# Kernel optimization log

Measured on AMD Instinct MI355X. Metric: run time of the kernel, lower is better.

## Reference

```python
import jax, jax.numpy as jnp
from jax import lax
import numpy as np

D_MODEL = 1024
BATCH = 8
SEQ = 2048
DEPTH = 4

MEM_LEN = 256
MIX_WIDTH = D_MODEL
HGRN_WIDTH = MIX_WIDTH // 2
MLSTM_WIDTH = MIX_WIDTH - HGRN_WIDTH
HGRN_HEADS = 4
MLSTM_HEADS = 4
MLSTM_HEAD_DIM = MLSTM_WIDTH // MLSTM_HEADS
CONV_WIDTH = 5
XATTN_HEADS = 4
XATTN_HEAD_DIM = D_MODEL // XATTN_HEADS
D_FF = 4 * D_MODEL
CHUNK = 64
NORM_EPS = 1e-6
MLSTM_FGATE_BIAS = 3.0
IN_SPLITS = (HGRN_WIDTH, HGRN_WIDTH, HGRN_WIDTH, HGRN_WIDTH, HGRN_WIDTH,
             MLSTM_WIDTH, MLSTM_WIDTH, MLSTM_WIDTH, MLSTM_WIDTH,
             MLSTM_HEADS, MLSTM_HEADS, MLSTM_HEADS, MLSTM_HEADS)
D_IN = 5 * HGRN_WIDTH + 4 * MLSTM_WIDTH + 4 * MLSTM_HEADS


def rmsnorm(x, g):
    x32 = x.astype(jnp.float32)
    y = x32 * lax.rsqrt(jnp.mean(x32 * x32, axis=-1, keepdims=True) + NORM_EPS)
    return (y * g.astype(jnp.float32)).astype(x.dtype)


def head_rmsnorm(h, g, n_heads):
    b, s, w = h.shape
    h32 = h.astype(jnp.float32).reshape(b, s, n_heads, w // n_heads)
    h32 = h32 * lax.rsqrt(jnp.mean(h32 * h32, axis=-1, keepdims=True) + NORM_EPS)
    return (h32.reshape(b, s, w) * g.astype(jnp.float32)).astype(h.dtype)


def split_cols(t, sizes):
    idx = np.cumsum(np.array(sizes))[:-1].tolist()
    return jnp.split(t, idx, axis=-1)


def to_heads(t, n_heads):
    b, s, w = t.shape
    return t.reshape(b, s, n_heads, w // n_heads).transpose(0, 2, 1, 3)


def from_heads(t):
    b, h, s, d = t.shape
    return t.transpose(0, 2, 1, 3).reshape(b, s, h * d)


def to_chunks(t):
    b, h, s = t.shape[:3]
    t = t.reshape(b, h, s // CHUNK, CHUNK, *t.shape[3:])
    return jnp.moveaxis(t, 2, 0)


def from_chunks(t):
    t = jnp.moveaxis(t, 0, 2)
    b, h, n, c = t.shape[:4]
    return t.reshape(b, h, n * c, *t.shape[4:])


def flip_seq(t):
    return jnp.flip(t, axis=2)


def hgrn2_scan(q, k, v, log_f):
    b, h, _, dk = q.shape
    dv = v.shape[-1]
    tril = jnp.tril(jnp.ones((CHUNK, CHUNK), dtype=bool))

    def step(state, xs):
        qc, kc, vc, lfc = xs
        cum = jnp.cumsum(lfc, axis=-2)
        o_inter = jnp.einsum('bhtd,bhde->bhte', qc * jnp.exp(cum), state)
        diff = cum[:, :, :, None, :] - cum[:, :, None, :, :]
        decay = jnp.exp(jnp.where(tril[:, :, None], diff, -jnp.inf))
        scores = jnp.einsum('bhtd,bhsd,bhtsd->bhts', qc, kc, decay)
        o_intra = jnp.einsum('bhts,bhse->bhte', scores, vc)
        cum_last = cum[:, :, -1:, :]
        k_dec = kc * jnp.exp(cum_last - cum)
        state = (jnp.exp(cum_last[:, :, 0, :])[..., None] * state
                 + jnp.einsum('bhsd,bhse->bhde', k_dec, vc))
        return state, o_inter + o_intra

    s0 = jnp.zeros((b, h, dk, dv), jnp.float32)
    xs = tuple(to_chunks(t.astype(jnp.float32)) for t in (q, k, v, log_f))
    _, o = lax.scan(step, s0, xs)
    return from_chunks(o)


def mlstm_scan(q, k, v, ig, log_fg):
    b, h, _, d = q.shape
    tril = jnp.tril(jnp.ones((CHUNK, CHUNK), dtype=bool))

    def step(carry, xs):
        c_st, n_st, m = carry
        qc, kc, vc, igc, lfc = xs
        cum = jnp.cumsum(lfc, axis=-1)
        log_d = cum[..., :, None] - cum[..., None, :] + igc[..., None, :]
        log_d = jnp.where(tril, log_d, -jnp.inf)
        log_inter = cum + m[..., None]
        m_t = jnp.maximum(jnp.max(log_d, axis=-1), log_inter)
        d_mat = jnp.exp(log_d - m_t[..., None])
        w_inter = jnp.exp(log_inter - m_t)
        scores = jnp.einsum('bhtd,bhsd->bhts', qc, kc) * d_mat
        num = (jnp.einsum('bhts,bhse->bhte', scores, vc)
               + w_inter[..., None] * jnp.einsum('bhtd,bhde->bhte', qc, c_st))
        den = jnp.sum(scores, axis=-1) + w_inter * jnp.einsum('bhtd,bhd->bht', qc, n_st)
        h_out = num / jnp.maximum(jnp.abs(den), jnp.exp(-m_t))[..., None]
        cum_last = cum[..., -1]
        log_w = cum_last[..., None] - cum + igc
        m_new = jnp.maximum(cum_last + m, jnp.max(log_w, axis=-1))
        carry_w = jnp.exp(cum_last + m - m_new)
        k_w = kc * jnp.exp(log_w - m_new[..., None])[..., None]
        c_st = carry_w[..., None, None] * c_st + jnp.einsum('bhsd,bhse->bhde', k_w, vc)
        n_st = carry_w[..., None] * n_st + jnp.sum(k_w, axis=-2)
        return (c_st, n_st, m_new), h_out

    init = (jnp.zeros((b, h, d, d), jnp.float32),
            jnp.zeros((b, h, d), jnp.float32),
            jnp.zeros((b, h), jnp.float32))
    xs = tuple(to_chunks(t.astype(jnp.float32)) for t in (q, k, v, ig, log_fg))
    _, hs = lax.scan(step, init, xs)
    return from_chunks(hs)


def layer_lower_bounds(logits):
    p = jax.nn.softmax(logits.astype(jnp.float32), axis=1)
    c = jnp.cumsum(p, axis=1)
    return c - c[:, :1]


def lower_bounded_log_forget(z, lb):
    z = z.astype(jnp.float32)
    return jnp.logaddexp(jnp.log(lb), jnp.log1p(-lb) + jax.nn.log_sigmoid(z))


def centred_dwconv(x, w, b):
    y = lax.conv_general_dilated(
        x, w[:, None, :], window_strides=(1,),
        padding=[(CONV_WIDTH // 2, CONV_WIDTH // 2)],
        dimension_numbers=('NWC', 'WIO', 'NWC'),
        feature_group_count=x.shape[-1])
    return y + b


def token_mixer(xn, w_in, b_in, lb_fwd, lb_bwd, conv_w, conv_b, hgrn_g, mlstm_g, w_out):
    proj = xn @ w_in + b_in
    (h_q, h_f_fwd, h_f_bwd, h_i, h_g,
     m_q, m_k, m_v, m_o,
     m_ig_fwd, m_ig_bwd, m_fg_fwd, m_fg_bwd) = split_cols(proj, IN_SPLITS)

    q_h = to_heads(jax.nn.silu(h_q), HGRN_HEADS)
    v_h = to_heads(h_i, HGRN_HEADS)
    lf_fwd = to_heads(lower_bounded_log_forget(h_f_fwd, lb_fwd), HGRN_HEADS)
    lf_bwd = to_heads(lower_bounded_log_forget(h_f_bwd, lb_bwd), HGRN_HEADS)
    k_fwd = -jnp.expm1(lf_fwd)
    k_bwd = -jnp.expm1(lf_bwd)
    o_h = (hgrn2_scan(q_h, k_fwd, v_h, lf_fwd)
           + flip_seq(hgrn2_scan(flip_seq(q_h), flip_seq(k_bwd), flip_seq(v_h), flip_seq(lf_bwd))))
    hgrn_out = head_rmsnorm(from_heads(o_h).astype(xn.dtype), hgrn_g, HGRN_HEADS) * jax.nn.silu(h_g)

    qk = jax.nn.silu(centred_dwconv(jnp.concatenate([m_q, m_k], axis=-1), conv_w, conv_b))
    m_q, m_k = jnp.split(qk, 2, axis=-1)
    q_m = to_heads(m_q, MLSTM_HEADS)
    k_m = to_heads(m_k, MLSTM_HEADS) * (MLSTM_HEAD_DIM ** -0.5)
    v_m = to_heads(m_v, MLSTM_HEADS)
    ig_fwd = jnp.swapaxes(m_ig_fwd, 1, 2).astype(jnp.float32)
    ig_bwd = jnp.swapaxes(m_ig_bwd, 1, 2).astype(jnp.float32)
    lfg_fwd = jax.nn.log_sigmoid(jnp.swapaxes(m_fg_fwd, 1, 2).astype(jnp.float32))
    lfg_bwd = jax.nn.log_sigmoid(jnp.swapaxes(m_fg_bwd, 1, 2).astype(jnp.float32))
    h_m = (mlstm_scan(q_m, k_m, v_m, ig_fwd, lfg_fwd)
           + flip_seq(mlstm_scan(flip_seq(q_m), flip_seq(k_m), flip_seq(v_m),
                                 flip_seq(ig_bwd), flip_seq(lfg_bwd))))
    mlstm_out = head_rmsnorm(from_heads(h_m).astype(xn.dtype), mlstm_g, MLSTM_HEADS) * jax.nn.sigmoid(m_o)

    return jnp.concatenate([hgrn_out, mlstm_out], axis=-1) @ w_out


def cross_attention(xn, memn, w_q, w_kv, w_o):
    b, s, _ = xn.shape
    q = (xn @ w_q).reshape(b, s, XATTN_HEADS, XATTN_HEAD_DIM)
    k, v = jnp.split(memn @ w_kv, 2, axis=-1)
    k = k.reshape(b, -1, XATTN_HEADS, XATTN_HEAD_DIM)
    v = v.reshape(b, -1, XATTN_HEADS, XATTN_HEAD_DIM)
    scores = jnp.einsum('bqhd,bkhd->bhqk', q, k).astype(jnp.float32) * (XATTN_HEAD_DIM ** -0.5)
    p = jax.nn.softmax(scores, axis=-1).astype(v.dtype)
    o = jnp.einsum('bhqk,bkhd->bqhd', p, v).reshape(b, s, D_MODEL)
    return o @ w_o


def squared_relu_mlp(xn, w_up, w_down):
    return jnp.square(jax.nn.relu(xn @ w_up)) @ w_down


def setup_inputs(seed: int = 0) -> dict:
    key = jax.random.key(seed)
    ks = jax.random.split(key, 20)

    def nrm(k, shape, scale):
        return jax.random.normal(k, shape, jnp.float32) * scale

    def gain(k, shape):
        return 1.0 + 0.05 * jax.random.normal(k, shape, jnp.float32)

    fgate_offset = jnp.concatenate([jnp.zeros((D_IN - 2 * MLSTM_HEADS,), jnp.float32),
                                    jnp.full((2 * MLSTM_HEADS,), MLSTM_FGATE_BIAS, jnp.float32)])
    return {
        "x": nrm(ks[0], (BATCH, SEQ, D_MODEL), 1.0),
        "mem": nrm(ks[1], (BATCH, MEM_LEN, D_MODEL), 1.0),
        "norm_mix": gain(ks[2], (DEPTH, D_MODEL)),
        "norm_xattn": gain(ks[3], (DEPTH, D_MODEL)),
        "norm_mem": gain(ks[4], (DEPTH, D_MODEL)),
        "norm_mlp": gain(ks[5], (DEPTH, D_MODEL)),
        "norm_final": gain(ks[6], (D_MODEL,)),
        "w_in": nrm(ks[7], (DEPTH, D_MODEL, D_IN), D_MODEL ** -0.5),
        "b_in": nrm(ks[8], (DEPTH, D_IN), 0.02) + fgate_offset,
        "hgrn_lb_logits": nrm(ks[9], (2, DEPTH, HGRN_WIDTH), 0.5),
        "hgrn_norm": gain(ks[10], (DEPTH, HGRN_WIDTH)),
        "mlstm_conv_w": nrm(ks[11], (DEPTH, CONV_WIDTH, 2 * MLSTM_WIDTH), CONV_WIDTH ** -0.5),
        "mlstm_conv_b": nrm(ks[12], (DEPTH, 2 * MLSTM_WIDTH), 0.02),
        "mlstm_norm": gain(ks[13], (DEPTH, MLSTM_WIDTH)),
        "w_out": nrm(ks[14], (DEPTH, MIX_WIDTH, D_MODEL), MIX_WIDTH ** -0.5),
        "w_xq": nrm(ks[15], (DEPTH, D_MODEL, D_MODEL), D_MODEL ** -0.5),
        "w_xkv": nrm(ks[16], (DEPTH, D_MODEL, 2 * D_MODEL), D_MODEL ** -0.5),
        "w_xo": nrm(ks[17], (DEPTH, D_MODEL, D_MODEL), D_MODEL ** -0.5),
        "w_up": nrm(ks[18], (DEPTH, D_MODEL, D_FF), D_MODEL ** -0.5),
        "w_down": nrm(ks[19], (DEPTH, D_FF, D_MODEL), D_FF ** -0.5),
    }


def reference(x, mem, norm_mix, norm_xattn, norm_mem, norm_mlp, norm_final, w_in, b_in,
              hgrn_lb_logits, hgrn_norm, mlstm_conv_w, mlstm_conv_b, mlstm_norm, w_out,
              w_xq, w_xkv, w_xo, w_up, w_down):
    lb = layer_lower_bounds(hgrn_lb_logits)
    for l in range(DEPTH):
        x = x + token_mixer(rmsnorm(x, norm_mix[l]), w_in[l], b_in[l], lb[0, l], lb[1, l],
                            mlstm_conv_w[l], mlstm_conv_b[l], hgrn_norm[l], mlstm_norm[l], w_out[l])
        x = x + cross_attention(rmsnorm(x, norm_xattn[l]), rmsnorm(mem, norm_mem[l]),
                                w_xq[l], w_xkv[l], w_xo[l])
        x = x + squared_relu_mlp(rmsnorm(x, norm_mlp[l]), w_up[l], w_down[l])
    return rmsnorm(x, norm_final)
```

## Files before the change

### kernel.hip

```cpp
#include <hip/hip_runtime.h>
#include <cstdio>
#include <cstdint>
namespace pg8 {
#define PG8_LAS __attribute__((address_space(3)))
typedef unsigned short bf16_t;
typedef short bf16x8 __attribute__((ext_vector_type(8)));
typedef float f32x4 __attribute__((ext_vector_type(4)));
typedef float f32x2 __attribute__((ext_vector_type(2)));
typedef unsigned u32x4 __attribute__((ext_vector_type(4)));
constexpr int WCS = 64, BJS = 32;
constexpr int BM = 256, BK = 64, HALF = 128, HTB = HALF * BK * 2  , STAGE_BYTES = 8 * HTB, NXCD = 8, WGM = 8;

__host__ __device__ __forceinline__ int lds_byte(int r, int c) { const int st = (r >> 4) * 2 + (c >> 5), rr = r & 15, cc = c & 31, ob = rr * 64 + cc * 2; return st * 1024 + (ob ^ (((ob >> 9) & 1) << 5)); }
__host__ __device__ __forceinline__ void stage_rc(int b, int& R, int& C) { const int st = b / 1024, sb = b % 1024, swz = sb ^ (((sb >> 9) & 1) << 5); R = (st >> 1) * 16 + swz / 64; C = (st & 1) * 32 + (swz % 64) / 2; }
__host__ __device__ __forceinline__ int perm32(int rho) { const int n = rho >> 4, i = rho & 15; return 8 * (i >> 2) + 4 * n + (i & 3); }

struct Unit { int pm, pn; };
struct Gemm { const bf16_t* A; const bf16_t* Bt; int lda, ldb, K; size_t ajump, am, am8, an3, bn, bm3, bm8; };
__device__ __forceinline__ Gemm plain_gemm(const bf16_t* A, const bf16_t* Bt, int lda, int ldb, int K) { Gemm g; g.A = A; g.Bt = Bt; g.lda = lda; g.ldb = ldb; g.K = K; g.ajump = 0; g.am = (size_t)512 * lda; g.am8 = 0; g.an3 = 0; g.bn = (size_t)512 * ldb; g.bm3 = 0; g.bm8 = 0; return g; }
template <int MODE> __device__ __forceinline__ const char* a_base(const Gemm& g, const Unit& u) { return (const char*)g.A + (size_t)u.pm * g.am + (size_t)(u.pm >> 3) * g.am8 + (size_t)(u.pn & 3) * g.an3; }
template <int MODE> __device__ __forceinline__ const char* b_base(const Gemm& g, const Unit& u) { return (const char*)g.Bt + (size_t)u.pn * g.bn + (size_t)(u.pm & 3) * g.bm3 + (size_t)(u.pm >> 3) * g.bm8; }

struct StaticOrder {
    int nM, nN, nwg, G, c;
// ... 366 lines not shown
#undef PG8_LDB
#undef PG8_MMA
#undef PG8_WAIT_V
#undef PG8_WAIT_L
#undef PG8_BAR
#undef PG8_SCHED
}
}

constexpr int NWAVES = 8, NTHREADS = 512;
constexpr int DM = 1024, NB = 8, SEQ = 2048, DEPTH = 4, MEMLEN = 256, DIN = 4624, DINP = 4864, DFF = 4096;
constexpr int M = NB * SEQ;
constexpr int MMEM = NB * MEMLEN;

constexpr size_t MiB = 1u << 20;
constexpr size_t WS_CTL = 0, CTL_ZERO_BYTES = 1 * MiB;
constexpr size_t WS_SS = 2 * MiB;
constexpr size_t WS_LB = 3 * MiB;
constexpr size_t WS_W = 4 * MiB;
constexpr size_t WO_IN = 0, WO_OUT = 10 * MiB, WO_XQ = 12 * MiB, WO_XO = 14 * MiB, WO_UP = 16 * MiB, WO_DOWN = 24 * MiB;
constexpr size_t WS_KX = 36 * MiB, WS_VT = 52 * MiB;
constexpr size_t WS_XB = 68 * MiB;
constexpr size_t WS_R = 100 * MiB;
constexpr size_t SLAB = pg8::SLAB;
constexpr size_t S_QH = 0, S_VH = 2 * MiB, S_GG = 4 * MiB, S_MQ = 6 * MiB, S_MK = 8 * MiB, S_MV = 10 * MiB, S_MO = 12 * MiB,
                 S_GT = pg8::SL_GT, S_LF = pg8::SL_LF, S_OF = pg8::SL_OF, S_OB = pg8::SL_OB;
constexpr size_t S_P = 0, S_MT = S_MQ, S_NT = S_MK;
constexpr size_t S_H = 0;
constexpr size_t R_END = 8 * SLAB;
constexpr size_t OT_MEMB = 32 * MiB, OT_WKT = 36 * MiB, OT_WVT = 44 * MiB;
constexpr size_t WS_W2 = WS_R + R_END;
constexpr size_t WS_END = WS_W2 + 32 * MiB;
constexpr int CW_BAR = 4096;
constexpr int RING_BYTES = 131072, LDSCTL_OFF = 133120, MISC_OFF = LDSCTL_OFF + 320, LDS_BYTES = 147456;

#define GAS __attribute__((address_space(1)))
#define LAS __attribute__((address_space(3)))
typedef unsigned short bf16;
typedef unsigned v4u __attribute__((ext_vector_type(4)));
typedef float f32x4 __attribute__((ext_vector_type(4)));
#define LDS_WAIT() asm volatile("s_waitcnt lgkmcnt(0)" ::: "memory")
#define VM_WAIT() asm volatile("s_waitcnt vmcnt(0)" ::: "memory")
__device__ __forceinline__ unsigned f2bf(float f) { unsigned u = __builtin_bit_cast(unsigned, f); return (u + 0x7fffu + ((u >> 16) & 1u)) >> 16; }
__device__ __forceinline__ unsigned pk2(float lo, float hi) { return f2bf(lo) | (f2bf(hi) << 16); }
__device__ __forceinline__ float bf2f(unsigned short b) { return __builtin_bit_cast(float, (unsigned)b << 16); }
__device__ __forceinline__ float bflo(unsigned w) { return __builtin_bit_cast(float, w << 16); }
__device__ __forceinline__ float bfhi(unsigned w) { return __builtin_bit_cast(float, w & 0xffff0000u); }

#define XB_TMO      128
#define XB_XCNT(j)  (256  + 64 * (j))
#define XB_XSUB(j)  (1280 + 64 * (j))
#define XB_XGEN(j)  (2304 + 64 * (j))
#define XB_TOP      3328
#define XB_TOPGEN   3392
#define XCD_BAR_WORDS 3456
#define XB_LFLAG(j) (3456 + 64 * (j))
#define XB_SPIN_CAP (1u << 18)

__device__ __forceinline__ unsigned xb_ld(unsigned* p)              { return __hip_atomic_load(p, __ATOMIC_RELAXED, __HIP_MEMORY_SCOPE_AGENT); }
__device__ __forceinline__ unsigned xb_add(unsigned* p, unsigned v) { return __hip_atomic_fetch_add(p, v, __ATOMIC_RELAXED, __HIP_MEMORY_SCOPE_AGENT); }
__device__ __forceinline__ unsigned xb_xcc_id() { return (unsigned)__builtin_amdgcn_s_getreg((3 << 11) | 20) & 0xFu; }
#define XB_SPIN(cond, bar) do { unsigned _sp = 0; while (cond) { __builtin_amdgcn_s_sleep(1); \
    if ((++_sp & 255u) == 0u) { if (xb_ld(&(bar)[XB_TMO])) break; if (_sp > XB_SPIN_CAP) { atomicAdd(&(bar)[XB_TMO], 1u); break; } } } } while (0)

struct XcdBarrier {
    unsigned* bar; unsigned x;
    volatile LAS unsigned* st;
// ... 131 lines not shown
#pragma unroll
          for (int j = 0; j < 4; ++j) { v[j] = xr[64 * j]; s += (v[j][0] * v[j][0] + v[j][1] * v[j][1]) + (v[j][2] * v[j][2] + v[j][3] * v[j][3]); }
          const float rs = 1.0f / sqrtf(wave_sum(s, lane) * (1.0f / DM) + 1e-6f);
          unsigned long long* o8 = (unsigned long long*)(MB + (size_t)m * DM) + lane;
#pragma unroll
          for (int j = 0; j < 4; ++j) o8[64 * j] = (unsigned long long)pk2(v[j][0] * rs, v[j][1] * rs) | ((unsigned long long)pk2(v[j][2] * rs, v[j][3] * rs) << 32); } }
    { float* scr = (float*)(lds + wave * 16384); bf16* WKT = (bf16*)((unsigned char*)a->out + OT_WKT); bf16* WVT = (bf16*)((unsigned char*)a->out + OT_WVT);
      for (int it = gw; it < DEPTH * 2 * 512; it += ngw) { const int l = it >> 10, part = (it >> 9) & 1, r = it & 511;
          transpose_item(a->in[I_WXKV] + (size_t)l * DM * 2048 + part * 1024, 2048, 1024, (part ? WVT : WKT) + (size_t)l * 1024 * DM, DM, a->in[I_NMEM] + l * DM, 1.f, scr, r, 32, lane); } }
    convert_layer(a, 0, lds, gw, ngw, wave, lane);
}
__device__ __forceinline__ void final_phase(KArgs a, int gw, int ngw, int lane) {
    const float* g = a->in[I_NFINAL] + lane * 16; const bf16* XB = (const bf16*)(a->ws + WS_XB);
    f32x4 gg[4];
#pragma unroll
    for (int j = 0; j < 4; ++j) gg[j] = *(const f32x4*)(g + 4 * j);
    for (int m = gw; m < M; m += ngw) { const v4u w0 = *(const v4u*)(XB + (size_t)m * DM + lane * 16), w1 = *(const v4u*)(XB + (size_t)m * DM + lane * 16 + 8);
        float x[16]; float s = 0.f;
#pragma unroll
        for (int j = 0; j < 4; ++j) { x[2 * j] = bflo(w0[j]); x[2 * j + 1] = bfhi(w0[j]); x[8 + 2 * j] = bflo(w1[j]); x[8 + 2 * j + 1] = bfhi(w1[j]); }
#pragma unroll
        for (int j = 0; j < 16; ++j) s += x[j] * x[j];
        const float rs = 1.0f / sqrtf(wave_sum(s, lane) * (1.0f / DM) + 1e-6f);
        f32x4* o = (f32x4*)(a->out + (size_t)m * DM + lane * 16);
#pragma unroll
        for (int j = 0; j < 4; ++j) o[j] = (f32x4){x[4 * j] * rs * gg[j][0], x[4 * j + 1] * rs * gg[j][1], x[4 * j + 2] * rs * gg[j][2], x[4 * j + 3] * rs * gg[j][3]}; }
}
namespace sc {
typedef short bf16x8 __attribute__((ext_vector_type(8)));
typedef float f32x4 __attribute__((ext_vector_type(4)));
typedef float f32x2 __attribute__((ext_vector_type(2)));
typedef unsigned u32x2 __attribute__((ext_vector_type(2)));
constexpr int LQ = 272, LS = 144;
constexpr int O_QS = 0, O_KS = O_QS + 64 * LQ, O_KDT = O_KS + 64 * LQ, O_VT = O_KDT + 128 * LS, O_P = O_VT + 64 * LS, O_ST = O_P + 64 * LS, O_SEG = O_ST + 80 * LQ,
              O_DEC = O_SEG + 4096, O_SCAL = O_DEC + 512, O_NV = O_SCAL + 3072, O_PRE = O_NV + 1024, O_END = O_PRE + 3 * 32 * 64 * 4;
static_assert(O_END <= 131072, "scan LDS map");
#define SC_BAR() do { __builtin_amdgcn_sched_barrier(0); asm volatile("s_waitcnt lgkmcnt(0)" ::: "memory"); __builtin_amdgcn_s_barrier(); asm volatile("" ::: "memory"); __builtin_amdgcn_sched_barrier(0); } while (0)
__device__ __forceinline__ bf16x8 frag(const unsigned char* base, int row, int pitch, int kbyte) { return *(const bf16x8*)(base + row * pitch + kbyte); }
__device__ __forceinline__ unsigned cvt2(float lo, float hi) { return pg8::cvt_pk_bf16(lo, hi); }
typedef _Float16 h2_t __attribute__((ext_vector_type(2)));
__device__ __forceinline__ f32x2 h2f(unsigned w) { return __builtin_convertvector(__builtin_bit_cast(h2_t, w), f32x2); }

constexpr int CW_CONV = 8192;
template <int NF> __device__ __forceinline__ void head_sync(unsigned* cnt, unsigned want, int slot, unsigned n, int mode, int tid, int uni);
__device__ __forceinline__ void mlstm_conv_part(KArgs a, int l, int b, int h, int part, int tid, int uni) {
    const int pair = tid & 127, which = pair >> 6, dp = pair & 63, rr = tid >> 7;
    unsigned char* R = a->ws + WS_R;
    const unsigned* src = (const unsigned*)((const bf16*)(R + (size_t)b * SLAB + (which ? S_MK : S_MQ)) + h * 128);
    unsigned* dst = (unsigned*)((bf16*)((unsigned char*)a->out + (which ? 16 * MiB : 0)) + h * 128) + (size_t)b * SEQ * 256;
    const float* cw = a->in[I_CONVW] + (size_t)l * 5 * 1024 + which * 512 + h * 128 + 2 * dp; const float* cb = a->in[I_CONVB] + (size_t)l * 1024 + which * 512 + h * 128 + 2 * dp;
    f32x2 w[5]; const f32x2 bias = *(const f32x2*)cb; const float sc = which ? 0.08838834764831845f : 1.0f;
#pragma unroll
    for (int j = 0; j < 5; ++j) w[j] = *(const f32x2*)(cw + j * 1024);
    const int t0 = 256 * part + 64 * rr;
    f32x2 x0, x1, x2, x3;
    { const unsigned z = 0u; const unsigned a0 = t0 >= 2 ? src[(size_t)(t0 - 2) * 256 + dp] : z, a1 = t0 >= 1 ? src[(size_t)(t0 - 1) * 256 + dp] : z, a2 = src[(size_t)t0 * 256 + dp], a3 = src[(size_t)(t0 + 1) * 256 + dp];
      x0 = (f32x2){bflo(a0), bfhi(a0)}; x1 = (f32x2){bflo(a1), bfhi(a1)}; x2 = (f32x2){bflo(a2), bfhi(a2)}; x3 = (f32x2){bflo(a3), bfhi(a3)}; }
#pragma unroll 1
    for (int tb = 0; tb < 64; tb += 8) { unsigned raw[8];
#pragma unroll
        for (int i = 0; i < 8; ++i) { const int tn = t0 + tb + i + 2; raw[i] = src[(size_t)(tn < SEQ ? tn : SEQ - 1) * 256 + dp]; }
#pragma unroll
        for (int i = 0; i < 8; ++i) { const int t = t0 + tb + i; const f32x2 x4 = (t + 2 < SEQ) ? (f32x2){bflo(raw[i]), bfhi(raw[i])} : (f32x2){0.f, 0.f};
            const f32x2 y = bias + w[0] * x0 + w[1] * x1 + w[2] * x2 + w[3] * x3 + w[4] * x4;
            dst[(size_t)t * 256 + dp] = cvt2(y.x * pg8::sigm(y.x) * sc, y.y * pg8::sigm(y.y) * sc);
            x0 = x1; x1 = x2; x2 = x3; x3 = x4; } }
    head_sync<8>((unsigned*)(a->ws + WS_CTL) + CW_CONV + 64 * (4 * b + h), 8u * (unsigned)(l + 1), part, (unsigned)(l + 1), 0, tid, uni);
}

// ... 13 lines not shown
        __hip_atomic_fetch_add(cnt, 1u, __ATOMIC_RELAXED, __HIP_MEMORY_SCOPE_AGENT); } unsigned spins = 0;
        if (wait) { while (__hip_atomic_load(cnt, __ATOMIC_RELAXED, __HIP_MEMORY_SCOPE_AGENT) < want) { __builtin_amdgcn_s_sleep(2); if (++spins > (1u << 22)) break; }
            __builtin_amdgcn_fence(__ATOMIC_ACQUIRE, "agent"); asm volatile("s_waitcnt vmcnt(0)" ::: "memory"); } }
    __syncthreads();
}
__device__ __forceinline__ void mix_quarter(KArgs a, int l, int type, int b, int h, int qi, int tid, int uni) {
    head_sync<4>((unsigned*)(a->ws + WS_CTL) + CW_MIX + 64 * (32 * type + 4 * b + h), 4u * (unsigned)(l + 1), qi, (unsigned)(l + 1), 1, tid, uni);
    const int lane = tid & 63, wave = tid >> 6, c16 = (lane & 7) * 16;
    unsigned char* R = a->ws + WS_R;
    unsigned char* SLB = R + (size_t)b * SLAB;
    const bf16* OF = (const bf16*)(SLB + S_OF) + type * 512 + h * 128 + c16; const bf16* OB = (const bf16*)(SLB + S_OB) + type * 512 + h * 128 + c16;
    bf16* GD = (bf16*)(SLB + (type ? S_MO : S_GG)) + h * 128 + c16;
    const float* gn = a->in[type ? I_MNORM : I_HNORM] + l * 512 + h * 128 + c16;
    float g[16];
#pragma unroll
    for (int j = 0; j < 16; ++j) g[j] = gn[j];
#pragma unroll 2
    for (int ps = 0; ps < 8; ++ps) { const size_t m = (size_t)(512 * qi + 64 * ps + 8 * wave + (lane >> 3));
        const v4u f0 = *(const v4u*)(OF + m * 1024), f1 = *(const v4u*)(OF + m * 1024 + 8), b0 = *(const v4u*)(OB + m * 1024), b1 = *(const v4u*)(OB + m * 1024 + 8);
        const v4u g0 = *(const v4u*)(GD + m * 512), g1 = *(const v4u*)(GD + m * 512 + 8);
        float o[16]; float s_ = 0.f;
#pragma unroll
        for (int j = 0; j < 16; ++j) { const unsigned fw = j < 8 ? f0[(j >> 1) & 3] : f1[(j >> 1) & 3], bw = j < 8 ? b0[(j >> 1) & 3] : b1[(j >> 1) & 3];
            o[j] = ((j & 1) ? bfhi(fw) : bflo(fw)) + ((j & 1) ? bfhi(bw) : bflo(bw)); s_ += o[j] * o[j]; }
        s_ += pg8::sx(s_, 1, lane); s_ += pg8::sx(s_, 2, lane); s_ += pg8::sx(s_, 4, lane);
        const float rs = __builtin_amdgcn_rsqf(s_ * (1.0f / 128.0f) + 1e-6f);
        v4u w0, w1;
#pragma unroll
        for (int j = 0; j < 16; j += 2) { const unsigned gw2 = j < 8 ? g0[(j >> 1) & 3] : g1[(j >> 1) & 3];
            const float z0 = bflo(gw2), z1 = bfhi(gw2), s0_ = pg8::sigm(z0), s1_ = pg8::sigm(z1);
            const unsigned pk = cvt2(o[j] * rs * g[j] * (type ? s0_ : z0 * s0_), o[j + 1] * rs * g[j + 1] * (type ? s1_ : z1 * s1_));
            if (j < 8) w0[(j >> 1) & 3] = pk; else w1[(j >> 1) & 3] = pk; }
        *(v4u*)(GD + m * 512) = w0; *(v4u*)(GD + m * 512 + 8) = w1; }
}

template <int TYPE> __device__ __forceinline__ void scan_item(KArgs a, int l, int item, unsigned char* lds, int tid, int uni) {
    const int lane = tid & 63, wave = __builtin_amdgcn_readfirstlane(tid >> 6), fr = lane & 15, fq = lane >> 4;
    const int dir = (item >> 6) & 1, b = (item >> 3) & 7, h = (item >> 1) & 3, half = item & 1;
    unsigned char* R = a->ws + WS_R + (size_t)b * SLAB;
    bf16* OUT = (bf16*)(R + (dir ? S_OB : S_OF)) + TYPE * 512 + h * 128 + half * 64;
    const int dp = lane, rg = wave;
    const int ep = tid & 31, sv = tid >> 5;
    const int rstep = dir ? -1 : 1;
    const int row00 = dir ? SEQ - 1 : 0;
#define SC_RLO(c) (dir ? row00 - ((c) * 64 + 63) : row00 + (c) * 64)
#define SC_LR(p) (dir ? 63 - (p) : (p))
    unsigned lfh[2][8], qv[2][8], kv[2][8], vv[2][4];
    const unsigned* Qb = (const unsigned*)((const bf16*)(TYPE == 0 ? R + S_QH : (unsigned char*)a->out + (size_t)b * SEQ * 1024) + h * 128);
    const unsigned* Kb = (const unsigned*)((const bf16*)((unsigned char*)a->out + 16 * MiB + (size_t)b * SEQ * 1024) + h * 128);
    const unsigned* Vb = (const unsigned*)((const bf16*)(R + (TYPE == 0 ? S_VH : S_MV)) + h * 128 + half * 64);
    const unsigned* Lb = (const unsigned*)((const unsigned short*)(R + S_LF) + (size_t)dir * SEQ * 512 + h * 128);
    const float* GT = (const float*)(R + S_GT) + dir * 4 + h;
    const unsigned voffv = (unsigned)(SC_LR(4 * sv) * 256 + ep);
    const unsigned voffg = (unsigned)(SC_LR(lane) * 16);
#define SC_LOAD(c, u) do { long rlo_ = SC_RLO(c); asm volatile("" : "+s"(rlo_));     \
        if (TYPE == 0) { _Pragma("unroll") for (int i = 0; i < 8; ++i) { const long r = (rlo_ + SC_LR(8 * rg + i)) * 256; lfh[u][i] = Lb[r + dp]; qv[u][i] = Qb[r + dp]; } } \
        else { _Pragma("unroll") for (int i = 0; i < 8; ++i) { const long r = (rlo_ + SC_LR(8 * rg + i)) * 256; qv[u][i] = Qb[r + dp]; kv[u][i] = Kb[r + dp]; } \
        } \
        _Pragma("unroll") for (int i = 0; i < 4; ++i) { const unsigned vo_ = voffv + (unsigned)(rstep * i * 256); vv[u][i] = Vb[rlo_ * 256 + vo_]; } } while (0)
    f32x4 Sacc[4], Sx = (f32x4){0.f, 0.f, 0.f, 0.f};
#pragma unroll
    for (int et = 0; et < 4; ++et) Sacc[et] = (f32x4){0.f, 0.f, 0.f, 0.f};
    bf16x8 ONES; { const short o_ = (fr & 3) == 0 ? (short)0x3F80 : (short)0; ONES = (bf16x8){o_, o_, o_, o_, o_, o_, o_, o_}; }
    float m_prev = 0.f;
    for (int i = tid; i < 80 * LQ / 4; i += NTHREADS) ((unsigned*)(lds + O_ST))[i] = 0u;
    f32x2* SEG = (f32x2*)(lds + O_SEG); float* DEC = (float*)(lds + O_DEC); float* SCL = (float*)(lds + O_SCAL);
    float* PRE = (float*)(lds + O_PRE);
    if (TYPE == 1) {
        for (int cc = wave; cc < SEQ / 64; cc += NWAVES) { const long rl = SC_RLO(cc); const float gi_ = GT[rl * 16 + voffg], gf_ = GT[rl * 16 + voffg + 8];
            float cum = gf_;
#pragma unroll
            for (int o = 1; o < 64; o <<= 1) { const float t_ = pg8::sx_up(cum, o, lane); if (lane >= o) cum += t_; }
            const float bb = gi_ - cum; float pm = bb;
#pragma unroll
            for (int o = 1; o < 64; o <<= 1) { const float t_ = pg8::sx_up(pm, o, lane); if (lane >= o) pm = fmaxf(pm, t_); }
            PRE[cc * 64 + lane] = cum; PRE[2048 + cc * 64 + lane] = bb; PRE[4096 + cc * 64 + lane] = pm; } }
    if (TYPE == 1) head_sync<8>((unsigned*)(a->ws + WS_CTL) + CW_CONV + 64 * (4 * b + h), 8u * (unsigned)(l + 1), 0, (unsigned)(l + 1), 2, tid, uni);
    SC_LOAD(0, 0); SC_LOAD(1, 1);
    SC_BAR();
    f32x2 cl7 = (f32x2){0.f, 0.f};
#define SC_S1A(cn, u) do { if (TYPE == 0) { f32x2 p_ = (f32x2){1.f, 1.f}; _Pragma("unroll") for (int i = 0; i < 8; ++i) p_ = p_ * h2f(lfh[u][i]); f32x2 c_; c_.x = __logf(fmaxf(p_.x, 1e-37f)); c_.y = __logf(fmaxf(p_.y, 1e-37f)); cl7 = c_; SEG[rg * 64 + dp] = c_; } \
        else if (wave == 0) { const float cum = PRE[(cn) * 64 + lane], bb = PRE[2048 + (cn) * 64 + lane], pm = PRE[4096 + (cn) * 64 + lane], cum_last = PRE[(cn) * 64 + 63], pm_last = PRE[4096 + (cn) * 64 + 63]; \
            const float li = cum + m_prev, mt = fmaxf(cum + pm, li); \
            const float m_new = fmaxf(cum_last + m_prev, cum_last + pm_last); \
            float* W_ = SCL + ((cn) & 1) * 384; W_[lane] = cum - mt; W_[64 + lane] = bb; W_[128 + lane] = __expf(li - mt); W_[192 + lane] = __expf(-mt); W_[256 + lane] = __expf(cum_last + bb - m_new); if (lane == 0) W_[320] = __expf(cum_last + m_prev - m_new); \
            m_prev = m_new; } } while (0)
    SC_S1A(0, 0);
    SC_BAR();
#pragma unroll 1
    for (int c0 = 0; c0 < SEQ / 64; c0 += 2)
#pragma unroll
    for (int u = 0; u < 2; ++u) { const int c = c0 + u;
        const float* SA = SCL + (c & 1) * 384; const float* SB = SA + 64; const float* SWI = SA + 128; const float* SEM = SA + 192; const float* SWK = SA + 256; const float* SCAR = SA + 320;
        (void)SB; (void)SWI; (void)SEM; (void)SWK; (void)SCAR;
        { asm volatile("" : "+v"(vv[u][0]), "+v"(vv[u][1]), "+v"(vv[u][2]), "+v"(vv[u][3]));
#pragma unroll
          for (int i = 0; i < 8; i += 4) { asm volatile("" : "+v"(qv[u][i]), "+v"(qv[u][i + 1]), "+v"(qv[u][i + 2]), "+v"(qv[u][i + 3])); if (TYPE == 1) asm volatile("" : "+v"(kv[u][i]), "+v"(kv[u][i + 1]), "+v"(kv[u][i + 2]), "+v"(kv[u][i + 3])); }
          unsigned kd0[4], kd1[4];
          if (TYPE == 0) { f32x2 pre = (f32x2){0.f, 0.f}, tot = pre;
#pragma unroll
              for (int j = 0; j < 8; ++j) { const f32x2 s_ = SEG[j * 64 + dp]; tot += s_; if (j < rg) pre += s_; }
              f32x2 f[8], kk[8];
#pragma unroll
              for (int i = 0; i < 8; ++i) { f[i] = h2f(lfh[u][i]); kk[i] = 1.0f - f[i]; }
              f32x2 E; E.x = __expf(pre.x); E.y = __expf(pre.y);
              f32x2 G; { const f32x2 ex = tot - (pre + cl7); G.x = __expf(ex.x); G.y = __expf(ex.y); }
              float kdx[8], kdy[8];
#pragma unroll
              for (int i = 7; i >= 0; --i) { const f32x2 kd = kk[i] * G; kdx[i] = kd.x; kdy[i] = kd.y; G = G * f[i]; }
#pragma unroll
              for (int i = 0; i < 8; ++i) { const int p = 8 * rg + i; E = E * f[i];
                  const f32x2 qs = (f32x2){bflo(qv[u][i]), bfhi(qv[u][i])} * E;
                  f32x2 ks; ks.x = kk[i].x * __builtin_amdgcn_rcpf(fmaxf(E.x, 1e-35f)); ks.y = kk[i].y * __builtin_amdgcn_rcpf(fmaxf(E.y, 1e-35f));
                  *(unsigned*)(lds + O_QS + p * LQ + dp * 4) = cvt2(qs.x, qs.y);
                  *(unsigned*)(lds + O_KS + p * LQ + dp * 4) = cvt2(ks.x, ks.y); }
#pragma unroll
              for (int i = 0; i < 4; ++i) { kd0[i] = cvt2(kdx[2 * i], kdx[2 * i + 1]); kd1[i] = cvt2(kdy[2 * i], kdy[2 * i + 1]); }
              if (rg == 0) { f32x2 dd; dd.x = __expf(tot.x); dd.y = __expf(tot.y); *(f32x2*)(DEC + 2 * dp) = dd; }
          } else {
              const f32x4 wk0 = *(const f32x4*)(SWK + 8 * rg), wk1 = *(const f32x4*)(SWK + 8 * rg + 4);
              float kdx[8], kdy[8];
#pragma unroll
              for (int i = 0; i < 8; ++i) { const int p = 8 * rg + i;
                  *(unsigned*)(lds + O_QS + p * LQ + dp * 4) = qv[u][i];
                  *(unsigned*)(lds + O_KS + p * LQ + dp * 4) = kv[u][i];
                  const float w_ = i < 4 ? wk0[i & 3] : wk1[i & 3]; kdx[i] = bflo(kv[u][i]) * w_; kdy[i] = bfhi(kv[u][i]) * w_; }
#pragma unroll
              for (int i = 0; i < 4; ++i) { kd0[i] = cvt2(kdx[2 * i], kdx[2 * i + 1]); kd1[i] = cvt2(kdy[2 * i], kdy[2 * i + 1]); }
          }
          *(v4u*)(lds + O_KDT + (2 * dp) * LS + 16 * rg) = (v4u){kd0[0], kd0[1], kd0[2], kd0[3]};
          *(v4u*)(lds + O_KDT + (2 * dp + 1) * LS + 16 * rg) = (v4u){kd1[0], kd1[1], kd1[2], kd1[3]};
          u32x2 w0, w1; w0.x = (vv[u][0] & 0xffffu) | (vv[u][1] << 16); w0.y = (vv[u][2] & 0xffffu) | (vv[u][3] << 16); w1.x = (vv[u][0] >> 16) | (vv[u][1] & 0xffff0000u); w1.y = (vv[u][2] >> 16) | (vv[u][3] & 0xffff0000u);
          *(u32x2*)(lds + O_VT + (2 * ep) * LS + 8 * sv) = w0; *(u32x2*)(lds + O_VT + (2 * ep + 1) * LS + 8 * sv) = w1; }
        SC_BAR();
        if (c + 2 < SEQ / 64) SC_LOAD(c + 2, u);
        const int tt = wave >> 1, c2 = (wave & 1) * 2;
        f32x4 oacc[2]; float dqv = 0.f;
        { f32x4 sacc[2]; sacc[0] = sacc[1] = oacc[0] = oacc[1] = (f32x4){0.f, 0.f, 0.f, 0.f};
          bf16x8 Bq[4], Ak[2][4], As[2][4], Ax[4];
#pragma unroll
          for (int ks = 0; ks < 4; ++ks) { const int kb = (32 * ks + 8 * fq) * 2; Bq[ks] = frag(lds + O_QS, 16 * tt + fr, LQ, kb);
#pragma unroll
              for (int j = 0; j < 2; ++j) { Ak[j][ks] = frag(lds + O_KS, 16 * (c2 + j) + fr, LQ, kb); As[j][ks] = frag(lds + O_ST, 16 * (c2 + j) + fr, LQ, kb); }
              if (TYPE == 1) Ax[ks] = frag(lds + O_ST, 64 + fr, LQ, kb); }
#pragma unroll
          for (int ks = 0; ks < 4; ++ks)
#pragma unroll
              for (int j = 0; j < 2; ++j) { sacc[j] = __builtin_amdgcn_mfma_f32_16x16x32_bf16(Ak[j][ks], Bq[ks], sacc[j], 0, 0, 0);
                                            oacc[j] = __builtin_amdgcn_mfma_f32_16x16x32_bf16(As[j][ks], Bq[ks], oacc[j], 0, 0, 0); }
          if (TYPE == 1) { f32x4 ox = (f32x4){0.f, 0.f, 0.f, 0.f};
#pragma unroll
              for (int ks = 0; ks < 4; ++ks) ox = __builtin_amdgcn_mfma_f32_16x16x32_bf16(Ax[ks], Bq[ks], ox, 0, 0, 0);
              dqv = ox[0]; }
          const int t_ = 16 * tt + fr; const float sa = TYPE == 1 ? SA[t_] : 0.f;
#pragma unroll
          for (int j = 0; j < 2; ++j) { const int s0 = 16 * (c2 + j) + 4 * fq; f32x4 pv = sacc[j];
              if (TYPE == 1) { const f32x4 sb = *(const f32x4*)(SB + s0);
#pragma unroll
                  for (int r = 0; r < 4; ++r) pv[r] *= __expf(fminf(sa + sb[r], 0.f)); }
#pragma unroll
              for (int r = 0; r < 4; ++r) pv[r] = (s0 + r <= t_) ? pv[r] : 0.f;
              u32x2 w; w.x = cvt2(pv[0], pv[1]); w.y = cvt2(pv[2], pv[3]);
              *(u32x2*)(lds + O_P + t_ * LS + s0 * 2) = w; } }
        SC_BAR();
        { const int t_ = 16 * tt + fr;
          bf16x8 Bp[2], Vf[2][2], Vs[4][2], Kd[2];
#pragma unroll
          for (int ks = 0; ks < 2; ++ks) { const int kb = (32 * ks + 8 * fq) * 2; Bp[ks] = frag(lds + O_P, t_, LS, kb);
#pragma unroll
              for (int j = 0; j < 2; ++j) Vf[j][ks] = frag(lds + O_VT, 16 * (c2 + j) + fr, LS, kb); }
#pragma unroll
          for (int ks = 0; ks < 2; ++ks) { const int kb = (32 * ks + 8 * fq) * 2; Kd[ks] = frag(lds + O_KDT, 16 * wave + fr, LS, kb);
#pragma unroll
              for (int et = 0; et < 4; ++et) Vs[et][ks] = frag(lds + O_VT, 16 * et + fr, LS, kb); }
          float wi = 1.f, sem = 0.f; f32x4 dv;
          if (TYPE == 0) dv = *(const f32x4*)(DEC + 16 * wave + 4 * fq); else { wi = SWI[t_]; sem = SEM[t_]; const float cr = SCAR[0]; dv = (f32x4){cr, cr, cr, cr}; }
          f32x4 pacc[2], px; pacc[0] = pacc[1] = px = (f32x4){0.f, 0.f, 0.f, 0.f};
#pragma unroll
          for (int ks = 0; ks < 2; ++ks) {
              pacc[0] = __builtin_amdgcn_mfma_f32_16x16x32_bf16(Vf[0][ks], Bp[ks], pacc[0], 0, 0, 0);
              pacc[1] = __builtin_amdgcn_mfma_f32_16x16x32_bf16(Vf[1][ks], Bp[ks], pacc[1], 0, 0, 0);
              if (TYPE == 1) px = __builtin_amdgcn_mfma_f32_16x16x32_bf16(ONES, Bp[ks], px, 0, 0, 0); }
#pragma unroll
          for (int et = 0; et < 4; ++et) Sacc[et] = Sacc[et] * dv;
          if (TYPE == 1) Sx = Sx * dv;
#pragma unroll
          for (int ks = 0; ks < 2; ++ks) {
#pragma unroll
              for (int et = 0; et < 4; ++et) Sacc[et] = __builtin_amdgcn_mfma_f32_16x16x32_bf16(Kd[ks], Vs[et][ks], Sacc[et], 0, 0, 0);
              if (TYPE == 1) Sx = __builtin_amdgcn_mfma_f32_16x16x32_bf16(Kd[ks], ONES, Sx, 0, 0, 0); }
          float rden = 1.f;
          if (TYPE == 1) { const float dn = px[0] + wi * dqv;
              rden = __builtin_amdgcn_rcpf(fmaxf(fabsf(dn), sem)); }
          bf16* orow = OUT + (size_t)SC_RLO(c) * 1024 + (unsigned)(SC_LR(t_) * 1024 + 4 * fq);
#pragma unroll
          for (int j = 0; j < 2; ++j) { f32x4 o;
              if (TYPE == 0) o = pacc[j] + oacc[j]; else o = (pacc[j] + oacc[j] * wi) * rden;
              u32x2 w; w.x = cvt2(o[0], o[1]); w.y = cvt2(o[2], o[3]);
              *(u32x2*)(orow + 16 * (c2 + j)) = w; }
#pragma unroll
          for (int et = 0; et < 4; ++et) { u32x2 w; w.x = cvt2(Sacc[et][0], Sacc[et][1]); w.y = cvt2(Sacc[et][2], Sacc[et][3]);
              *(u32x2*)(lds + O_ST + (16 * et + fr) * LQ + (16 * wave + 4 * fq) * 2) = w; }
          if (TYPE == 1) { u32x2 w; w.x = cvt2(Sx[0], Sx[1]); w.y = cvt2(Sx[2], Sx[3]);
              *(u32x2*)(lds + O_ST + (64 + fr) * LQ + (16 * wave + 4 * fq) * 2) = w; } }
        if (c + 1 < SEQ / 64) SC_S1A(c + 1, u ^ 1);
        SC_BAR();
    }
#undef SC_LOAD
#undef SC_RLO
#undef SC_LR
#undef SC_S1A
}
}
#define PH_BEGIN KArgs ap = fresh_args(); const int tid = fresh_tid(wave_s), lane = tid & 63, wave = __builtin_amdgcn_readfirstlane(tid >> 6); \
    const int gw = (int)blockIdx.x * NWAVES + wave, ngw = G * NWAVES; unsigned char* ws = ap->ws; unsigned char* R = ws + WS_R; \
    (void)lane; (void)gw; (void)ngw; (void)R;
__global__ void __launch_bounds__(NTHREADS, 2) fwd_kernel(Args args_unused) {
    extern __shared__ __attribute__((aligned(16))) unsigned char lds[];
    const int G = gridDim.x;
    const int wave_s = __builtin_amdgcn_readfirstlane(threadIdx.x >> 6);
    { PH_BEGIN
      for (int u = tid; u < (LDS_BYTES - LDSCTL_OFF) / 4; u += NTHREADS) ((unsigned*)(lds + LDSCTL_OFF))[u] = 0u;
      __syncthreads();
      (void)xcd_barrier_post((unsigned*)(ws + WS_CTL) + CW_BAR, (volatile LAS unsigned*)(lds + MISC_OFF) + 8, tid);
      prologue(ap, lds, gw, ngw, wave, lane, tid);
      }
#define BAR_OBJ() XcdBarrier b_; b_.bar = (unsigned*)(fresh_args()->ws + WS_CTL) + CW_BAR; b_.x = xb_xcc_id(); b_.st = (volatile LAS unsigned*)(lds + MISC_OFF) + 8
#define GRID_BAR() do { BAR_OBJ(); xcd_barrier<false>(b_, fresh_tid(wave_s)); } while (0)
#define BATCH_BAR() do { BAR_OBJ(); if (uni) xcd_barrier<true>(b_, fresh_tid(wave_s)); else xcd_barrier<false>(b_, fresh_tid(wave_s)); } while (0)
#define RING ((PG8_LAS unsigned char*)lds)
    typedef pg8::bf16_t bt;
    GRID_BAR();
    int vb, uni;
    { volatile LAS unsigned* st_ = (volatile LAS unsigned*)(lds + MISC_OFF) + 8;
      uni = __builtin_amdgcn_readfirstlane((int)st_[2]);
      vb = uni ? __builtin_amdgcn_readfirstlane((int)(st_[3] * 8u + xb_xcc_id())) : (int)blockIdx.x; }
#pragma unroll 1
    for (int l = 0; l < DEPTH; ++l) {
// ... 91 lines not shown
```

Before: 2.919 ms.

## Software-pipeline scan stage-1b of next chunk into current chunk's MFMA phase

Moves the per-chunk stage-1b preprocessing (decay-scaled Q/K staging, transposed K-decay and V tiles) out of its own barrier-separated phase and runs it for chunk c+1 while chunk c does its state-update MFMAs. KDT, VT and the decay vector are double-buffered in LDS for this, which grows the LDS footprint from 144 KiB to 160 KiB and moves the control region. One barrier per chunk is removed and the ALU work can overlap matrix work. The cost is more LDS use, which may limit occupancy, plus higher register pressure from keeping both chunks' values live.

```diff
diff --git a/kernel.hip b/kernel.hip
--- a/kernel.hip
+++ b/kernel.hip
@@ -422,7 +422,7 @@
 constexpr size_t WS_W2 = WS_R + R_END;
 constexpr size_t WS_END = WS_W2 + 32 * MiB;
 constexpr int CW_BAR = 4096;
-constexpr int RING_BYTES = 131072, LDSCTL_OFF = 133120, MISC_OFF = LDSCTL_OFF + 320, LDS_BYTES = 147456;
+constexpr int RING_BYTES = 131072, LDSCTL_OFF = 161792, MISC_OFF = LDSCTL_OFF + 320, LDS_BYTES = 163840;
 
 #define GAS __attribute__((address_space(1)))
 #define LAS __attribute__((address_space(3)))
@@ -620,9 +620,9 @@
 typedef float f32x2 __attribute__((ext_vector_type(2)));
 typedef unsigned u32x2 __attribute__((ext_vector_type(2)));
 constexpr int LQ = 272, LS = 144;
-constexpr int O_QS = 0, O_KS = O_QS + 64 * LQ, O_KDT = O_KS + 64 * LQ, O_VT = O_KDT + 128 * LS, O_P = O_VT + 64 * LS, O_ST = O_P + 64 * LS, O_SEG = O_ST + 80 * LQ,
-              O_DEC = O_SEG + 4096, O_SCAL = O_DEC + 512, O_NV = O_SCAL + 3072, O_PRE = O_NV + 1024, O_END = O_PRE + 3 * 32 * 64 * 4;
-static_assert(O_END <= 131072, "scan LDS map");
+constexpr int O_QS = 0, O_KS = O_QS + 64 * LQ, O_KDT = O_KS + 64 * LQ, O_VT = O_KDT + 128 * LS, O_KDT1 = O_VT + 64 * LS, O_VT1 = O_KDT1 + 128 * LS, O_P = O_VT1 + 64 * LS, O_ST = O_P + 64 * LS, O_SEG = O_ST + 80 * LQ,
+              O_DEC = O_SEG + 4096, O_SCAL = O_DEC + 1024, O_NV = O_SCAL + 3072, O_PRE = O_NV + 1024, O_END = O_PRE + 3 * 32 * 64 * 4;
+static_assert(O_END <= LDSCTL_OFF, "scan LDS map");
 #define SC_BAR() do { __builtin_amdgcn_sched_barrier(0); asm volatile("s_waitcnt lgkmcnt(0)" ::: "memory"); __builtin_amdgcn_s_barrier(); asm volatile("" ::: "memory"); __builtin_amdgcn_sched_barrier(0); } while (0)
 __device__ __forceinline__ bf16x8 frag(const unsigned char* base, int row, int pitch, int kbyte) { return *(const bf16x8*)(base + row * pitch + kbyte); }
 __device__ __forceinline__ unsigned cvt2(float lo, float hi) { return pg8::cvt_pk_bf16(lo, hi); }
@@ -702,6 +702,50 @@
             const unsigned pk = cvt2(o[j] * rs * g[j] * (type ? s0_ : z0 * s0_), o[j + 1] * rs * g[j + 1] * (type ? s1_ : z1 * s1_));
             if (j < 8) w0[(j >> 1) & 3] = pk; else w1[(j >> 1) & 3] = pk; }
         *(v4u*)(GD + m * 512) = w0; *(v4u*)(GD + m * 512 + 8) = w1; }
+}
+
+template <int TYPE> __device__ __forceinline__ void scan_s1b(unsigned char* lds, const int par, unsigned (&lfh)[8], unsigned (&qv)[8], unsigned (&kv)[8], unsigned (&vv)[4], const f32x2 cl7,
+                                                        const int dp, const int rg, const int ep, const int sv, const f32x2* SEG, const float* SWKp) {
+    const int okdt = par ? O_KDT1 : O_KDT, ovt = par ? O_VT1 : O_VT; float* DECp = (float*)(lds + O_DEC) + par * 128; (void)DECp; (void)SWKp; (void)cl7; (void)SEG;
+    { asm volatile("" : "+v"(vv[0]), "+v"(vv[1]), "+v"(vv[2]), "+v"(vv[3]));
+#pragma unroll
+      for (int i = 0; i < 8; i += 4) { asm volatile("" : "+v"(qv[i]), "+v"(qv[i + 1]), "+v"(qv[i + 2]), "+v"(qv[i + 3])); if (TYPE == 1) asm volatile("" : "+v"(kv[i]), "+v"(kv[i + 1]), "+v"(kv[i + 2]), "+v"(kv[i + 3])); }
+      unsigned kd0[4], kd1[4];
+      if (TYPE == 0) { f32x2 pre = (f32x2){0.f, 0.f}, tot = pre;
+#pragma unroll
+          for (int j = 0; j < 8; ++j) { const f32x2 s_ = SEG[j * 64 + dp]; tot += s_; if (j < rg) pre += s_; }
+          f32x2 f[8], kk[8];
+#pragma unroll
+          for (int i = 0; i < 8; ++i) { f[i] = h2f(lfh[i]); kk[i] = 1.0f - f[i]; }
+          f32x2 E; E.x = __expf(pre.x); E.y = __expf(pre.y);
+          f32x2 G; { const f32x2 ex = tot - (pre + cl7); G.x = __expf(ex.x); G.y = __expf(ex.y); }
+          float kdx[8], kdy[8];
+#pragma unroll
+          for (int i = 7; i >= 0; --i) { const f32x2 kd = kk[i] * G; kdx[i] = kd.x; kdy[i] = kd.y; G = G * f[i]; }
+#pragma unroll
+          for (int i = 0; i < 8; ++i) { const int p = 8 * rg + i; E = E * f[i];
+              const f32x2 qs = (f32x2){bflo(qv[i]), bfhi(qv[i])} * E;
+              f32x2 ks; ks.x = kk[i].x * __builtin_amdgcn_rcpf(fmaxf(E.x, 1e-35f)); ks.y = kk[i].y * __builtin_amdgcn_rcpf(fmaxf(E.y, 1e-35f));
+              *(unsigned*)(lds + O_QS + p * LQ + dp * 4) = cvt2(qs.x, qs.y);
+              *(unsigned*)(lds + O_KS + p * LQ + dp * 4) = cvt2(ks.x, ks.y); }
+#pragma unroll
+          for (int i = 0; i < 4; ++i) { kd0[i] = cvt2(kdx[2 * i], kdx[2 * i + 1]); kd1[i] = cvt2(kdy[2 * i], kdy[2 * i + 1]); }
+          if (rg == 0) { f32x2 dd; dd.x = __expf(tot.x); dd.y = __expf(tot.y); *(f32x2*)(DECp + 2 * dp) = dd; }
+      } else {
+          const f32x4 wk0 = *(const f32x4*)(SWKp + 8 * rg), wk1 = *(const f32x4*)(SWKp + 8 * rg + 4);
+          float kdx[8], kdy[8];
+#pragma unroll
+          for (int i = 0; i < 8; ++i) { const int p = 8 * rg + i;
+              *(unsigned*)(lds + O_QS + p * LQ + dp * 4) = qv[i];
+              *(unsigned*)(lds + O_KS + p * LQ + dp * 4) = kv[i];
+              const float w_ = i < 4 ? wk0[i & 3] : wk1[i & 3]; kdx[i] = bflo(kv[i]) * w_; kdy[i] = bfhi(kv[i]) * w_; }
+#pragma unroll
+          for (int i = 0; i < 4; ++i) { kd0[i] = cvt2(kdx[2 * i], kdx[2 * i + 1]); kd1[i] = cvt2(kdy[2 * i], kdy[2 * i + 1]); }
+      }
+      *(v4u*)(lds + okdt + (2 * dp) * LS + 16 * rg) = (v4u){kd0[0], kd0[1], kd0[2], kd0[3]};
+      *(v4u*)(lds + okdt + (2 * dp + 1) * LS + 16 * rg) = (v4u){kd1[0], kd1[1], kd1[2], kd1[3]};
+      u32x2 w0, w1; w0.x = (vv[0] & 0xffffu) | (vv[1] << 16); w0.y = (vv[2] & 0xffffu) | (vv[3] << 16); w1.x = (vv[0] >> 16) | (vv[1] & 0xffff0000u); w1.y = (vv[2] >> 16) | (vv[3] & 0xffff0000u);
+      *(u32x2*)(lds + ovt + (2 * ep) * LS + 8 * sv) = w0; *(u32x2*)(lds + ovt + (2 * ep + 1) * LS + 8 * sv) = w1; }
 }
 
 template <int TYPE> __device__ __forceinline__ void scan_item(KArgs a, int l, int item, unsigned char* lds, int tid, int uni) {
@@ -757,53 +801,15 @@
             m_prev = m_new; } } while (0)
     SC_S1A(0, 0);
     SC_BAR();
+    scan_s1b<TYPE>(lds, 0, lfh[0], qv[0], kv[0], vv[0], cl7, dp, rg, ep, sv, SEG, SCL + 256);
+    SC_LOAD(2, 0);
+    SC_BAR();
 #pragma unroll 1
     for (int c0 = 0; c0 < SEQ / 64; c0 += 2)
 #pragma unroll
     for (int u = 0; u < 2; ++u) { const int c = c0 + u;
         const float* SA = SCL + (c & 1) * 384; const float* SB = SA + 64; const float* SWI = SA + 128; const float* SEM = SA + 192; const float* SWK = SA + 256; const float* SCAR = SA + 320;
         (void)SB; (void)SWI; (void)SEM; (void)SWK; (void)SCAR;
-        { asm volatile("" : "+v"(vv[u][0]), "+v"(vv[u][1]), "+v"(vv[u][2]), "+v"(vv[u][3]));
-#pragma unroll
-          for (int i = 0; i < 8; i += 4) { asm volatile("" : "+v"(qv[u][i]), "+v"(qv[u][i + 1]), "+v"(qv[u][i + 2]), "+v"(qv[u][i + 3])); if (TYPE == 1) asm volatile("" : "+v"(kv[u][i]), "+v"(kv[u][i + 1]), "+v"(kv[u][i + 2]), "+v"(kv[u][i + 3])); }
-          unsigned kd0[4], kd1[4];
-          if (TYPE == 0) { f32x2 pre = (f32x2){0.f, 0.f}, tot = pre;
-#pragma unroll
-              for (int j = 0; j < 8; ++j) { const f32x2 s_ = SEG[j * 64 + dp]; tot += s_; if (j < rg) pre += s_; }
-              f32x2 f[8], kk[8];
-#pragma unroll
-              for (int i = 0; i < 8; ++i) { f[i] = h2f(lfh[u][i]); kk[i] = 1.0f - f[i]; }
-              f32x2 E; E.x = __expf(pre.x); E.y = __expf(pre.y);
-              f32x2 G; { const f32x2 ex = tot - (pre + cl7); G.x = __expf(ex.x); G.y = __expf(ex.y); }
-              float kdx[8], kdy[8];
-#pragma unroll
-              for (int i = 7; i >= 0; --i) { const f32x2 kd = kk[i] * G; kdx[i] = kd.x; kdy[i] = kd.y; G = G * f[i]; }
-#pragma unroll
-              for (int i = 0; i < 8; ++i) { const int p = 8 * rg + i; E = E * f[i];
-                  const f32x2 qs = (f32x2){bflo(qv[u][i]), bfhi(qv[u][i])} * E;
-                  f32x2 ks; ks.x = kk[i].x * __builtin_amdgcn_rcpf(fmaxf(E.x, 1e-35f)); ks.y = kk[i].y * __builtin_amdgcn_rcpf(fmaxf(E.y, 1e-35f));
-                  *(unsigned*)(lds + O_QS + p * LQ + dp * 4) = cvt2(qs.x, qs.y);
-                  *(unsigned*)(lds + O_KS + p * LQ + dp * 4) = cvt2(ks.x, ks.y); }
-#pragma unroll
-              for (int i = 0; i < 4; ++i) { kd0[i] = cvt2(kdx[2 * i], kdx[2 * i + 1]); kd1[i] = cvt2(kdy[2 * i], kdy[2 * i + 1]); }
-              if (rg == 0) { f32x2 dd; dd.x = __expf(tot.x); dd.y = __expf(tot.y); *(f32x2*)(DEC + 2 * dp) = dd; }
-          } else {
-              const f32x4 wk0 = *(const f32x4*)(SWK + 8 * rg), wk1 = *(const f32x4*)(SWK + 8 * rg + 4);
-              float kdx[8], kdy[8];
-#pragma unroll
-              for (int i = 0; i < 8; ++i) { const int p = 8 * rg + i;
-                  *(unsigned*)(lds + O_QS + p * LQ + dp * 4) = qv[u][i];
-                  *(unsigned*)(lds + O_KS + p * LQ + dp * 4) = kv[u][i];
-                  const float w_ = i < 4 ? wk0[i & 3] : wk1[i & 3]; kdx[i] = bflo(kv[u][i]) * w_; kdy[i] = bfhi(kv[u][i]) * w_; }
-#pragma unroll
-              for (int i = 0; i < 4; ++i) { kd0[i] = cvt2(kdx[2 * i], kdx[2 * i + 1]); kd1[i] = cvt2(kdy[2 * i], kdy[2 * i + 1]); }
-          }
-          *(v4u*)(lds + O_KDT + (2 * dp) * LS + 16 * rg) = (v4u){kd0[0], kd0[1], kd0[2], kd0[3]};
-          *(v4u*)(lds + O_KDT + (2 * dp + 1) * LS + 16 * rg) = (v4u){kd1[0], kd1[1], kd1[2], kd1[3]};
-          u32x2 w0, w1; w0.x = (vv[u][0] & 0xffffu) | (vv[u][1] << 16); w0.y = (vv[u][2] & 0xffffu) | (vv[u][3] << 16); w1.x = (vv[u][0] >> 16) | (vv[u][1] & 0xffff0000u); w1.y = (vv[u][2] >> 16) | (vv[u][3] & 0xffff0000u);
-          *(u32x2*)(lds + O_VT + (2 * ep) * LS + 8 * sv) = w0; *(u32x2*)(lds + O_VT + (2 * ep + 1) * LS + 8 * sv) = w1; }
-        SC_BAR();
-        if (c + 2 < SEQ / 64) SC_LOAD(c + 2, u);
         const int tt = wave >> 1, c2 = (wave & 1) * 2;
         f32x4 oacc[2]; float dqv = 0.f;
         { f32x4 sacc[2]; sacc[0] = sacc[1] = oacc[0] = oacc[1] = (f32x4){0.f, 0.f, 0.f, 0.f};
@@ -832,19 +838,22 @@
               for (int r = 0; r < 4; ++r) pv[r] = (s0 + r <= t_) ? pv[r] : 0.f;
               u32x2 w; w.x = cvt2(pv[0], pv[1]); w.y = cvt2(pv[2], pv[3]);
               *(u32x2*)(lds + O_P + t_ * LS + s0 * 2) = w; } }
+        if (c + 1 < SEQ / 64) SC_S1A(c + 1, u ^ 1);
         SC_BAR();
         { const int t_ = 16 * tt + fr;
           bf16x8 Bp[2], Vf[2][2], Vs[4][2], Kd[2];
 #pragma unroll
           for (int ks = 0; ks < 2; ++ks) { const int kb = (32 * ks + 8 * fq) * 2; Bp[ks] = frag(lds + O_P, t_, LS, kb);
 #pragma unroll
-              for (int j = 0; j < 2; ++j) Vf[j][ks] = frag(lds + O_VT, 16 * (c2 + j) + fr, LS, kb); }
-#pragma unroll
-          for (int ks = 0; ks < 2; ++ks) { const int kb = (32 * ks + 8 * fq) * 2; Kd[ks] = frag(lds + O_KDT, 16 * wave + fr, LS, kb);
-#pragma unroll
-              for (int et = 0; et < 4; ++et) Vs[et][ks] = frag(lds + O_VT, 16 * et + fr, LS, kb); }
+              for (int j = 0; j < 2; ++j) Vf[j][ks] = frag(lds + (u ? O_VT1 : O_VT), 16 * (c2 + j) + fr, LS, kb); }
+#pragma unroll
+          for (int ks = 0; ks < 2; ++ks) { const int kb = (32 * ks + 8 * fq) * 2; Kd[ks] = frag(lds + (u ? O_KDT1 : O_KDT), 16 * wave + fr, LS, kb);
+#pragma unroll
+              for (int et = 0; et < 4; ++et) Vs[et][ks] = frag(lds + (u ? O_VT1 : O_VT), 16 * et + fr, LS, kb); }
           float wi = 1.f, sem = 0.f; f32x4 dv;
-          if (TYPE == 0) dv = *(const f32x4*)(DEC + 16 * wave + 4 * fq); else { wi = SWI[t_]; sem = SEM[t_]; const float cr = SCAR[0]; dv = (f32x4){cr, cr, cr, cr}; }
+          if (TYPE == 0) dv = *(const f32x4*)(DEC + u * 128 + 16 * wave + 4 * fq); else { wi = SWI[t_]; sem = SEM[t_]; const float cr = SCAR[0]; dv = (f32x4){cr, cr, cr, cr}; }
+          if (c + 1 < SEQ / 64) { scan_s1b<TYPE>(lds, u ^ 1, lfh[u ^ 1], qv[u ^ 1], kv[u ^ 1], vv[u ^ 1], cl7, dp, rg, ep, sv, SEG, SCL + (u ^ 1) * 384 + 256);
+              if (c + 3 < SEQ / 64) SC_LOAD(c + 3, u ^ 1); }
           f32x4 pacc[2], px; pacc[0] = pacc[1] = px = (f32x4){0.f, 0.f, 0.f, 0.f};
 #pragma unroll
           for (int ks = 0; ks < 2; ++ks) {
@@ -873,7 +882,6 @@
               *(u32x2*)(lds + O_ST + (16 * et + fr) * LQ + (16 * wave + 4 * fq) * 2) = w; }
           if (TYPE == 1) { u32x2 w; w.x = cvt2(Sx[0], Sx[1]); w.y = cvt2(Sx[2], Sx[3]);
               *(u32x2*)(lds + O_ST + (64 + fr) * LQ + (16 * wave + 4 * fq) * 2) = w; } }
-        if (c + 1 < SEQ / 64) SC_S1A(c + 1, u ^ 1);
         SC_BAR();
     }
 #undef SC_LOAD
```

After: 2.882 ms, median of 3. Within noise of the previous version (-1.3%).
